# Optimization experiments

Measured on AMD Instinct MI355X. Metric: run time of the kernel, lower is better.

The kernel has to match this reference:

```python
"""One hybrid decoder layer with parallel head groups (Hymba-style integration).

The normalised residual stream feeds ONE combined input projection whose columns are
partitioned between two head groups:
  * group A (8 heads x 64): native sparse attention (compressed-block, gathered top-k
    selected-block and sliding-window branches, own K/V per branch, sigmoid gates),
  * group B (512 channels = 8 channel groups x 64): short gated convolution
    y = B * conv_w3(C * h),
and each group has its own SiLU gate path (Mamba-style widening). The gated group
outputs are concatenated and mapped back by ONE output projection, then added to x.

Inputs : x (BATCH, SEQ, D_MODEL) float32; every weight carries a leading DEPTH axis.
Output : (BATCH, SEQ, D_MODEL).
"""
import jax, jax.numpy as jnp
from jax import lax
import numpy as np

D_MODEL = 1024
BATCH = 8
SEQ = 4096
DEPTH = 1

D_MIX = D_MODEL
HEAD_DIM = 64
NSA_HEADS = 8
NSA_KV_HEADS = 2
NSA_GROUP = NSA_HEADS // NSA_KV_HEADS
D_NSA = NSA_HEADS * HEAD_DIM
D_KV = NSA_KV_HEADS * HEAD_DIM
D_CONV = D_MIX - D_NSA
CONV_WIDTH = 3
N_BRANCH = 3
ROPE_THETA = 500000.0
ROT_DIM = HEAD_DIM // 4
CMP_LEN = 32
CMP_STRIDE = 16
CMP_HIDDEN = 2 * HEAD_DIM
SEL_BLOCK = 64
SEL_TOPK = 16
WINDOW = 512
Q_BLOCK = 64
EPS = 1e-6
NEG_INF = -1e30
FORCE_SCORE = 1e9
SPLIT_SIZES = (D_NSA, 6 * D_KV, N_BRANCH * NSA_HEADS, D_NSA, D_CONV, D_CONV, D_CONV, D_CONV)
D_IN = sum(SPLIT_SIZES)
SPLIT_POINTS = tuple(int(v) for v in np.cumsum(SPLIT_SIZES)[:-1])


def rms_norm(x, w):
    xf = x.astype(jnp.float32)
    xf = xf * lax.rsqrt(jnp.mean(xf * xf, axis=-1, keepdims=True) + EPS)
    return (xf * w.astype(jnp.float32)).astype(x.dtype)


def apply_rope(x, pos):
    inv_freq = ROPE_THETA ** (-jnp.arange(0, ROT_DIM, 2, dtype=jnp.float32) / ROT_DIM)
    ang = pos.astype(jnp.float32)[:, None] * inv_freq[None, :]
    cos = jnp.cos(ang)[:, None, :]
    sin = jnp.sin(ang)[:, None, :]
    xr = x[..., :ROT_DIM].astype(jnp.float32)
    x1, x2 = xr[..., :ROT_DIM // 2], xr[..., ROT_DIM // 2:]
    rot = jnp.concatenate([x1 * cos - x2 * sin, x2 * cos + x1 * sin], axis=-1)
    return jnp.concatenate([rot.astype(x.dtype), x[..., ROT_DIM:]], axis=-1)


def masked_softmax(s, mask):
    p = jax.nn.softmax(jnp.where(mask, s, NEG_INF), axis=-1)
    return jnp.where(mask, p, 0.0)


def compress_blocks(kv, pos_emb, w1, b1, w2):
    B_, S_, G_, dh = kv.shape
    halves = kv.reshape(B_, S_ // CMP_STRIDE, CMP_STRIDE, G_, dh)
    blocks = jnp.concatenate([halves[:, :-1], halves[:, 1:]], axis=2)
    blocks = blocks + pos_emb[None, None, :, None, :]
    nc = blocks.shape[1]
    flat = jnp.moveaxis(blocks, 3, 2).reshape(B_, nc, G_, CMP_LEN * dh)
    hid = jax.nn.silu(jnp.einsum('bcgf,fh->bcgh', flat, w1) + b1)
    return jnp.einsum('bcgh,hd->bcgd', hid, w2)


def cmp_sel_overlap(nc, ns):
    cs = jnp.arange(nc) * CMP_STRIDE
    ce = cs + CMP_LEN
    ss = jnp.arange(ns) * SEL_BLOCK
    se = ss + SEL_BLOCK
    ov = jnp.clip(jnp.minimum(ce[:, None], se[None, :]) - jnp.maximum(cs[:, None], ss[None, :]), 0)
    return ov.astype(jnp.float32) / CMP_LEN


def hybrid_layer(x, norm_w, w_in, q_norm_w, k_norm_w, cmp_k_pos, cmp_k_w1, cmp_k_b1, cmp_k_w2,
                 cmp_v_pos, cmp_v_w1, cmp_v_b1, cmp_v_w2, conv_w, conv_b, w_out):
    B_, S_, _ = x.shape
    G, R, dh = NSA_KV_HEADS, NSA_GROUP, HEAD_DIM
    nc = S_ // CMP_STRIDE - 1
    ns = S_ // SEL_BLOCK
    n_sel = min(SEL_TOPK, ns)
    nqb = S_ // Q_BLOCK

    h = rms_norm(x, norm_w)
    proj = jnp.einsum('bsd,de->bse', h, w_in)
    q, kv_all, gate_logits, nsa_z, cv_h, cv_b, cv_c, cv_z = jnp.split(proj, SPLIT_POINTS, axis=-1)

    pos = jnp.arange(S_)
    q = apply_rope(rms_norm(q.reshape(B_, S_, NSA_HEADS, dh), q_norm_w), pos)
    k_c, v_c, k_s, v_s, k_w, v_w = [t.reshape(B_, S_, G, dh) for t in jnp.split(kv_all, 6, axis=-1)]
    cmp_end = jnp.arange(nc) * CMP_STRIDE + (CMP_LEN - 1)
    k_c = apply_rope(rms_norm(compress_blocks(k_c, cmp_k_pos, cmp_k_w1, cmp_k_b1, cmp_k_w2),
                              k_norm_w[0]), cmp_end)
    v_c = compress_blocks(v_c, cmp_v_pos, cmp_v_w1, cmp_v_b1, cmp_v_w2)
    k_s = apply_rope(rms_norm(k_s, k_norm_w[1]), pos)
    k_w = apply_rope(rms_norm(k_w, k_norm_w[2]), pos)
    k_sel_blk = k_s.reshape(B_, ns, SEL_BLOCK, G, dh).transpose(0, 3, 1, 2, 4)
    v_sel_blk = v_s.reshape(B_, ns, SEL_BLOCK, G, dh).transpose(0, 3, 1, 2, 4)
    pad = ((0, 0), (WINDOW, 0), (0, 0), (0, 0))
    k_w_pad = jnp.pad(k_w, pad)
    v_w_pad = jnp.pad(v_w, pad)
    overlap = cmp_sel_overlap(nc, ns)
    scale = HEAD_DIM ** -0.5
    b_ix = jnp.arange(B_)[:, None, None, None]
    g_ix = jnp.arange(G)[None, :, None, None]
    blk = jnp.arange(ns)
    tok_in_blk = jnp.arange(SEL_BLOCK)
    win_off = jnp.arange(Q_BLOCK + WINDOW)

    def query_block(args):
        qb, i = args
        t = i * Q_BLOCK + jnp.arange(Q_BLOCK)
        s_c = jnp.einsum('bgqrd,bcgd->bgqrc', qb, k_c).astype(jnp.float32) * scale
        p_c = masked_softmax(s_c, (cmp_end[None, :] <= t[:, None])[None, None, :, None, :])
        o_cmp = jnp.einsum('bgqrc,bcgd->bgqrd', p_c.astype(v_c.dtype), v_c)
        imp = jnp.einsum('bgqrc,cn->bgqn', p_c, overlap)
        cur = t[:, None] // SEL_BLOCK
        forced = (blk[None, :] == 0) | (blk[None, :] == cur) | (blk[None, :] == cur - 1)
        visible = blk[None, :] * SEL_BLOCK <= t[:, None]
        imp = jnp.where(forced, FORCE_SCORE, jnp.where(visible, imp, -1.0))
        _, idx = lax.top_k(imp, n_sel)
        k_g = k_sel_blk[b_ix, g_ix, idx]
        v_g = v_sel_blk[b_ix, g_ix, idx]
        s_s = jnp.einsum('bgqrd,bgqnld->bgqrnl', qb, k_g).astype(jnp.float32) * scale
        tok = idx[..., None] * SEL_BLOCK + tok_in_blk
        mask_s = tok <= t[None, None, :, None, None]
        n_tok = n_sel * SEL_BLOCK
        p_s = masked_softmax(s_s.reshape(B_, G, Q_BLOCK, R, n_tok),
                             mask_s.reshape(B_, G, Q_BLOCK, 1, n_tok))
        o_slc = jnp.einsum('bgqrm,bgqmd->bgqrd', p_s.astype(v_g.dtype),
                           v_g.reshape(B_, G, Q_BLOCK, n_tok, dh))
        start = i * Q_BLOCK
        k_wb = lax.dynamic_slice_in_dim(k_w_pad, start, Q_BLOCK + WINDOW, axis=1)
        v_wb = lax.dynamic_slice_in_dim(v_w_pad, start, Q_BLOCK + WINDOW, axis=1)
        key_pos = start - WINDOW + win_off
        mask_w = ((key_pos[None, :] <= t[:, None]) & (key_pos[None, :] > t[:, None] - WINDOW)
                  & (key_pos[None, :] >= 0))
        s_w = jnp.einsum('bgqrd,bkgd->bgqrk', qb, k_wb).astype(jnp.float32) * scale
        p_w = masked_softmax(s_w, mask_w[None, None, :, None, :])
        o_win = jnp.einsum('bgqrk,bkgd->bgqrd', p_w.astype(v_wb.dtype), v_wb)
        return o_cmp, o_slc, o_win

    q_blocks = q.reshape(B_, nqb, Q_BLOCK, G, R, dh).transpose(1, 0, 3, 2, 4, 5)
    o_cmp, o_slc, o_win = lax.map(query_block, (q_blocks, jnp.arange(nqb)))

    def unblock(o):
        return o.transpose(1, 0, 3, 2, 4, 5).reshape(B_, S_, NSA_HEADS, dh)

    gates = jax.nn.sigmoid(gate_logits.astype(jnp.float32)).astype(x.dtype)
    gates = gates.reshape(B_, S_, NSA_HEADS, N_BRANCH)
    o_nsa = (gates[..., 0:1] * unblock(o_cmp) + gates[..., 1:2] * unblock(o_slc)
             + gates[..., 2:3] * unblock(o_win))
    o_nsa = o_nsa.reshape(B_, S_, D_NSA) * jax.nn.silu(nsa_z)

    u = cv_c * cv_h
    conv = lax.conv_general_dilated(u, conv_w[:, None, :], window_strides=(1,),
                                    padding=[(CONV_WIDTH - 1, 0)],
                                    dimension_numbers=('NWC', 'WIO', 'NWC'),
                                    feature_group_count=D_CONV) + conv_b
    o_conv = cv_b * conv * jax.nn.silu(cv_z)

    mix = jnp.concatenate([o_nsa, o_conv], axis=-1)
    return x + jnp.einsum('bse,ed->bsd', mix, w_out)


def setup_inputs(seed: int = 0) -> dict:
    key = jax.random.key(seed)
    ks = jax.random.split(key, 17)
    L = DEPTH

    def nrm(k, shape, scale):
        return jax.random.normal(k, shape, jnp.float32) * scale

    f_in = CMP_LEN * HEAD_DIM
    return {
        "x": nrm(ks[0], (BATCH, SEQ, D_MODEL), 1.0),
        "norm_w": 1.0 + nrm(ks[1], (L, D_MODEL), 0.01),
        "w_in": nrm(ks[2], (L, D_MODEL, D_IN), D_MODEL ** -0.5),
        "q_norm_w": 1.0 + nrm(ks[3], (L, HEAD_DIM), 0.01),
        "k_norm_w": 1.0 + nrm(ks[4], (L, N_BRANCH, HEAD_DIM), 0.01),
        "cmp_k_pos": nrm(ks[5], (L, CMP_LEN, HEAD_DIM), 0.02),
        "cmp_k_w1": nrm(ks[6], (L, f_in, CMP_HIDDEN), f_in ** -0.5),
        "cmp_k_b1": nrm(ks[7], (L, CMP_HIDDEN), 0.01),
        "cmp_k_w2": nrm(ks[8], (L, CMP_HIDDEN, HEAD_DIM), CMP_HIDDEN ** -0.5),
        "cmp_v_pos": nrm(ks[9], (L, CMP_LEN, HEAD_DIM), 0.02),
        "cmp_v_w1": nrm(ks[10], (L, f_in, CMP_HIDDEN), f_in ** -0.5),
        "cmp_v_b1": nrm(ks[11], (L, CMP_HIDDEN), 0.01),
        "cmp_v_w2": nrm(ks[12], (L, CMP_HIDDEN, HEAD_DIM), CMP_HIDDEN ** -0.5),
        "conv_w": nrm(ks[13], (L, CONV_WIDTH, D_CONV), CONV_WIDTH ** -0.5),
        "conv_b": nrm(ks[14], (L, D_CONV), 0.01),
        "w_out": nrm(ks[15], (L, D_MIX, D_MODEL), D_MIX ** -0.5),
    }


def reference(x, norm_w, w_in, q_norm_w, k_norm_w, cmp_k_pos, cmp_k_w1, cmp_k_b1, cmp_k_w2,
              cmp_v_pos, cmp_v_w1, cmp_v_b1, cmp_v_w2, conv_w, conv_b, w_out):
    for l in range(DEPTH):
        x = hybrid_layer(x, norm_w[l], w_in[l], q_norm_w[l], k_norm_w[l], cmp_k_pos[l],
                         cmp_k_w1[l], cmp_k_b1[l], cmp_k_w2[l], cmp_v_pos[l], cmp_v_w1[l],
                         cmp_v_b1[l], cmp_v_w2[l], conv_w[l], conv_b[l], w_out[l])
    return x
```

## Files before the change

### kernel.hip

```cpp
#include <hip/hip_runtime.h>
#include <hip/hip_cooperative_groups.h>
#include <cstdio>
#include <cstdint>
namespace cg = cooperative_groups;

#ifndef FUSED
#define FUSED 1
#endif
#define REP0 1
#define REP1 1
#define REP2 1
#define REP3 1
#define REP4 1

#define DI __device__ __forceinline__
typedef unsigned short u16;
using bf16x8 = __attribute__((ext_vector_type(8))) short;
using s16x4 = __attribute__((ext_vector_type(4))) short;
using f32x4 = __attribute__((ext_vector_type(4))) float;
using f32x16 = __attribute__((ext_vector_type(16))) float;
using u32x4 = __attribute__((ext_vector_type(4))) unsigned;
using u32x2 = __attribute__((ext_vector_type(2))) unsigned;
typedef __bf16 bf2_t __attribute__((ext_vector_type(2)));
typedef float fl2_t __attribute__((ext_vector_type(2)));

constexpr int NTHREADS = 512;
constexpr int SEQ = 4096, DM = 1024, DIN = 3864, NROWS = 32768;
constexpr int LDK = 1088;
constexpr float EPS = 1e-6f;
constexpr float QSCALE = 0.125f * 1.4426950408889634f;
constexpr int SMEM_BYTES = 148480;

__constant__ float c_invf[8] = {1.0f, 0.1939227432012558f, 0.03760603070259094f, 0.007292664609849453f,
                                0.0014142135623842478f, 0.00027424818836152554f, 5.3182957344688475e-05f, 1.0313385246263351e-05f};

DI unsigned cvtpk(float lo, float hi) {
  fl2_t f = {lo, hi};
  bf2_t b = __builtin_convertvector(f, bf2_t);
  return __builtin_bit_cast(unsigned, b);
}
DI u16 f2bf(float x) { return (u16)(cvtpk(x, 0.f) & 0xffffu); }
DI float bf2f(u16 v) { return __uint_as_float(((unsigned)v) << 16); }
DI float bflo(unsigned v) { return __uint_as_float(v << 16); }
DI float bfhi(unsigned v) { return __uint_as_float(v & 0xffff0000u); }
DI float sigmoidf_(float v) { return __builtin_amdgcn_rcpf(1.0f + __builtin_amdgcn_exp2f(-1.4426950408889634f * v)); }
DI float siluf_(float v) { return v * __builtin_amdgcn_rcpf(1.0f + __builtin_amdgcn_exp2f(-1.4426950408889634f * v)); }
DI void glds16(const void* g, unsigned lds_base) {
  unsigned sv;
  asm volatile("s_mov_b32 %0, m0\n\ts_mov_b32 m0, %2\n\ts_nop 0\n\tglobal_load_lds_dwordx4 %1, off\n\ts_mov_b32 m0, %0" : "=&s"(sv) : "v"(g), "s"(lds_base) : "memory");
}
#define MFMA16(a, b, c) __builtin_amdgcn_mfma_f32_16x16x32_bf16((a), (b), (c), 0, 0, 0)
#define MFMA32(a, b, c) __builtin_amdgcn_mfma_f32_32x32x16_bf16((a), (b), (c), 0, 0, 0)

struct Params {
  const float *x, *norm_w, *w_in, *q_norm_w, *k_norm_w, *ck_pos, *ck_w1, *ck_b1, *ck_w2, *cv_pos, *cv_w1, *cv_b1, *cv_w2, *conv_w, *conv_b, *w_out;
  float* out;
  char* ws;
};
constexpr size_t al256(size_t v) { return (v + 255) & ~(size_t)255; }
constexpr size_t OFF_xb = 0;
DI u16* ws_xb(const Params& p) { return (u16*)(p.ws + OFF_xb); }
constexpr size_t OFF_winT = OFF_xb + al256((size_t)NROWS * LDK * 2);
DI u16* ws_winT(const Params& p) { return (u16*)(p.ws + OFF_winT); }
constexpr size_t OFF_woutT = OFF_winT + al256((size_t)4096 * LDK * 2);
DI u16* ws_woutT(const Params& p) { return (u16*)(p.ws + OFF_woutT); }
constexpr size_t OFF_w1kT = OFF_woutT + al256((size_t)1024 * LDK * 2);
DI u16* ws_w1kT(const Params& p) { return (u16*)(p.ws + OFF_w1kT); }
constexpr size_t OFF_w1vT = OFF_w1kT + al256((size_t)128 * 2048 * 2);
DI u16* ws_w1vT(const Params& p) { return (u16*)(p.ws + OFF_w1vT); }
constexpr size_t OFF_w2kT = OFF_w1vT + al256((size_t)128 * 2048 * 2);
DI u16* ws_w2kT(const Params& p) { return (u16*)(p.ws + OFF_w2kT); }
constexpr size_t OFF_w2vT = OFF_w2kT + al256((size_t)64 * 128 * 2);
DI u16* ws_w2vT(const Params& p) { return (u16*)(p.ws + OFF_w2vT); }
constexpr size_t OFF_Q = OFF_w2vT + al256((size_t)64 * 128 * 2);
DI u16* ws_Q(const Params& p) { return (u16*)(p.ws + OFF_Q); }
constexpr size_t OFF_Ks = OFF_Q + al256((size_t)NROWS * 512 * 2);
DI u16* ws_Ks(const Params& p) { return (u16*)(p.ws + OFF_Ks); }
constexpr size_t OFF_Kw = OFF_Ks + al256((size_t)16 * 4096 * 64 * 2);
DI u16* ws_Kw(const Params& p) { return (u16*)(p.ws + OFF_Kw); }
constexpr size_t OFF_Vst = OFF_Kw + al256((size_t)16 * 4096 * 64 * 2);
DI u16* ws_Vst(const Params& p) { return (u16*)(p.ws + OFF_Vst); }
constexpr size_t OFF_Vwt = OFF_Vst + al256((size_t)16 * 4096 * 64 * 2);
DI u16* ws_Vwt(const Params& p) { return (u16*)(p.ws + OFF_Vwt); }
constexpr size_t OFF_kcraw = OFF_Vwt + al256((size_t)16 * 4096 * 64 * 2);
DI u16* ws_kcraw(const Params& p) { return (u16*)(p.ws + OFF_kcraw); }
constexpr size_t OFF_vcraw = OFF_kcraw + al256((size_t)16 * 4096 * 64 * 2 + 4096);
DI u16* ws_vcraw(const Params& p) { return (u16*)(p.ws + OFF_vcraw); }
constexpr size_t OFF_Kc = OFF_vcraw + al256((size_t)16 * 4096 * 64 * 2 + 4096);
DI u16* ws_Kc(const Params& p) { return (u16*)(p.ws + OFF_Kc); }
constexpr size_t OFF_Vct = OFF_Kc + al256((size_t)16 * 256 * 64 * 2);
DI u16* ws_Vct(const Params& p) { return (u16*)(p.ws + OFF_Vct); }
constexpr size_t OFF_zs = OFF_Vct + al256((size_t)16 * 256 * 64 * 2);
DI u16* ws_zs(const Params& p) { return (u16*)(p.ws + OFF_zs); }
constexpr size_t OFF_cvb = OFF_zs + al256((size_t)NROWS * 512 * 2);
DI u16* ws_cvb(const Params& p) { return (u16*)(p.ws + OFF_cvb); }
constexpr size_t OFF_mix = OFF_cvb + al256((size_t)NROWS * 2048 * 2);
DI u16* ws_mix(const Params& p) { return (u16*)(p.ws + OFF_mix); }
constexpr size_t OFF_rs = OFF_mix + al256((size_t)NROWS * LDK * 2);
DI float* ws_rs(const Params& p) { return (float*)(p.ws + OFF_rs); }
constexpr size_t OFF_ckpart = OFF_rs + al256((size_t)NROWS * 4);
DI float* ws_ckpart(const Params& p) { return (float*)(p.ws + OFF_ckpart); }
constexpr size_t OFF_rope = OFF_ckpart + al256((size_t)16 * 128 * 4);
DI float* ws_rope(const Params& p) { return (float*)(p.ws + OFF_rope); }
constexpr size_t OFF_gates = OFF_rope + al256((size_t)4096 * 8 * 2 * 4);
DI float* ws_gates(const Params& p) { return (float*)(p.ws + OFF_gates); }
constexpr size_t OFF_counter = OFF_gates + al256((size_t)NROWS * 24 * 4);
DI unsigned* ws_counter(const Params& p) { return (unsigned*)(p.ws + OFF_counter); }
constexpr size_t WS_TOTAL = OFF_counter + al256((size_t)256);


DI void transpose_tile(const float* __restrict__ src, u16* __restrict__ dst, int K, int N, const float* __restrict__ scale, int kt, int nt, char* smem, int ldd) {
  float* tile = (float*)smem;
  const int tid = threadIdx.x;
#pragma unroll
  for (int i = 0; i < 8; ++i) {
    const int kk = i * 8 + (tid >> 6), nn = tid & 63, n = nt * 64 + nn, k = kt * 64 + kk;
    float v = (n < N) ? src[(size_t)k * N + n] : 0.f;
    if (scale) v *= scale[k];
    tile[kk * 65 + nn] = v;
  }
  __syncthreads();
#pragma unroll
  for (int i = 0; i < 8; ++i) {
    const int nn = i * 8 + (tid >> 6), kk = tid & 63;
    dst[(size_t)(nt * 64 + nn) * ldd + kt * 64 + kk] = f2bf(tile[kk * 65 + nn]);
  }
  __syncthreads();
}

__device__ void phase_prep(const Params& p, char* smem, int bid, int nb) {
  int tid_ = threadIdx.x; asm volatile("" : "+v"(tid_));
  const int tid = tid_, lane = tid & 63, wid = __builtin_amdgcn_readfirstlane(tid >> 6);
  constexpr int J_X = 1024, J_TW = 1024, J_TO = 256, J_T1 = 64, J_T2 = 2, J_CK = 16, J_ROPE = 64;
  constexpr int TOTAL = J_X + J_TW + J_TO + 2 * J_T1 + 2 * J_T2 + J_CK + J_ROPE;
  if (bid == 0 && tid < 8) ws_counter(p)[tid] = 0u;
  for (int j = bid; j < TOTAL; j += nb) {
    int jj = j;
    if (jj < J_X) {
      const int row0 = jj * 32 + wid * 4;
      float4 v[4][4]; float ss[4];
#pragma unroll
      for (int r = 0; r < 4; ++r) {
        const float4* xr = (const float4*)(p.x + (size_t)(row0 + r) * DM);
#pragma unroll
        for (int i = 0; i < 4; ++i) v[r][i] = xr[i * 64 + lane];
      }
#pragma unroll
      for (int r = 0; r < 4; ++r) {
        float a = 0.f;
#pragma unroll
        for (int i = 0; i < 4; ++i) a += v[r][i].x * v[r][i].x + v[r][i].y * v[r][i].y + v[r][i].z * v[r][i].z + v[r][i].w * v[r][i].w;
#pragma unroll
        for (int o = 32; o >= 1; o >>= 1) a += __shfl_xor(a, o);
        ss[r] = a;
      }
#pragma unroll
      for (int r = 0; r < 4; ++r) {
        if (lane == 0) ws_rs(p)[row0 + r] = rsqrtf(ss[r] * (1.0f / DM) + EPS);
#pragma unroll
        for (int i = 0; i < 4; ++i) {
          u32x2 o; o[0] = cvtpk(v[r][i].x, v[r][i].y); o[1] = cvtpk(v[r][i].z, v[r][i].w);
          const int rr_ = row0 + r;
          *(u32x2*)(ws_xb(p) + ((size_t)((rr_ >> 8) * 16 + i * 4 + (lane >> 4)) * 256 + (rr_ & 255)) * 64 + (lane & 15) * 4) = o;
        }
      }
      continue;
    }
    jj -= J_X;
    if (jj < J_TW) { transpose_tile(p.w_in, ws_winT(p), 1024, DIN, p.norm_w, jj & 15, jj >> 4, smem, LDK); continue; }
    jj -= J_TW;
    if (jj < J_TO) { transpose_tile(p.w_out, ws_woutT(p), 1024, 1024, nullptr, jj & 15, jj >> 4, smem, LDK); continue; }
    jj -= J_TO;
    if (jj < J_T1) { transpose_tile(p.ck_w1, ws_w1kT(p), 2048, 128, nullptr, jj & 31, jj >> 5, smem, 2048); continue; }
    jj -= J_T1;
    if (jj < J_T1) { transpose_tile(p.cv_w1, ws_w1vT(p), 2048, 128, nullptr, jj & 31, jj >> 5, smem, 2048); continue; }
    jj -= J_T1;
    if (jj < J_T2) { transpose_tile(p.ck_w2, ws_w2kT(p), 128, 64, nullptr, jj, 0, smem, 128); continue; }
    jj -= J_T2;
    if (jj < J_T2) { transpose_tile(p.cv_w2, ws_w2vT(p), 128, 64, nullptr, jj, 0, smem, 128); continue; }
    jj -= J_T2;
    if (jj < J_CK) {
      const int which = jj >> 3, chunk = jj & 7, hh = tid & 127, sub = tid >> 7;
      const float* pos = which ? p.cv_pos : p.ck_pos;
      const float* w1 = which ? p.cv_w1 : p.ck_w1;
      float acc = 0.f;
      const int f0 = chunk * 256 + sub * 64;
      float pv_[64], wv_[64];
#pragma unroll
      for (int f = 0; f < 64; ++f) { pv_[f] = pos[f0 + f]; wv_[f] = w1[(size_t)(f0 + f) * 128 + hh]; }
#pragma unroll
      for (int f = 0; f < 64; ++f) acc += pv_[f] * wv_[f];
      float* red = (float*)smem;
      red[sub * 128 + hh] = acc;
      __syncthreads();
      if (tid < 128) ws_ckpart(p)[(which * 8 + chunk) * 128 + tid] = red[tid] + red[128 + tid] + red[256 + tid] + red[384 + tid];
      __syncthreads();
      continue;
    }
    jj -= J_CK;
    {
      const int idx = jj * 512 + tid, pos = idx >> 3, fi = idx & 7;
      const float ang = (float)pos * c_invf[fi];
      float s, c; sincosf(ang, &s, &c);
      ws_rope(p)[idx * 2] = c; ws_rope(p)[idx * 2 + 1] = s;
    }
  }
}

DI int kimg_off(int row, int d) { return row * 64 + (((d >> 3) ^ ((row >> 1) & 7)) * 8) + (d & 7); }
DI int vimg_off(int d, int key) {
  const int kp = (key & ~12) | ((key & 4) << 1) | ((key & 8) >> 1);
  return d * 64 + (((kp >> 3) ^ ((d >> 1) & 7)) * 8) + (kp & 7);
}

constexpr int G_ASZ = 256 * 128, G_BSZ = 256 * 128, G_STAGE = G_ASZ + G_BSZ;
constexpr int G_ROPE = 2 * G_STAGE, G_RS = G_ROPE + 256 * 64;
static_assert(G_RS + 1024 <= SMEM_BYTES, "GEMM LDS layout exceeds the dynamic LDS size");
#define WAIT_VM(n) asm volatile("s_waitcnt vmcnt(" #n ")" ::: "memory")

template <int EPI>
__device__ void gemm_phase(const Params& p, char* smem, int bid, int nb) {
  constexpr int NT = EPI == 0 ? 16 : 4;
  constexpr int MT = 128;
  const u16* __restrict__ A = EPI == 0 ? ws_xb(p) : ws_mix(p);
  const u16* __restrict__ Bt = EPI == 0 ? ws_winT(p) : ws_woutT(p);
  int tid_ = threadIdx.x; asm volatile("" : "+v"(tid_));
  const int tid = tid_, lane = tid & 63, wid = __builtin_amdgcn_readfirstlane(tid >> 6), fr = lane & 15, fq = lane >> 4;
  const int wr = wid >> 2, wc = wid & 3;
  const bool xmap = (nb == 256);
  const int xcd = bid & 7, li = bid >> 3;
  const int ntiles = xmap ? (EPI == 0 ? 8 : 2) : (MT * NT - bid + nb - 1) / nb;
  auto tile_of = [&](int ti, int& m0, int& n0) {
    if (xmap) {
      const int sg = ti * 8 + xcd;
      if (EPI == 0) { m0 = ((sg >> 1) * 4 + (li >> 3)) * 256; n0 = ((sg & 1) * 8 + (li & 7)) * 256; }
      else { m0 = (sg * 8 + (li >> 2)) * 256; n0 = (li & 3) * 256; }
    } else { const int tile = bid + ti * nb; const int mt = tile / NT; m0 = mt * 256; n0 = (tile - mt * NT) * 256; }
  };
  const int nsteps = ntiles * 16;
  const unsigned lds0 = (unsigned)(uintptr_t)smem;
  const int gsw = (lane & 7) ^ ((wid & 1) * 4 + (lane >> 4));
  const int grow = wid * 8 + (lane >> 3);
  auto issue = [&](int step, int stage) {
    int m0, n0; tile_of(step >> 4, m0, n0);
    const int kt = step & 15;
    const u16* ag = EPI == 0 ? A + ((size_t)((m0 >> 8) * 16 + kt) * 256 + grow) * 64 + gsw * 8 : A + (size_t)(m0 + grow) * LDK + kt * 64 + gsw * 8;
    const size_t astep = EPI == 0 ? (size_t)64 * 64 : (size_t)64 * LDK;
    const int brow = EPI == 0 ? ((grow & ~31) | ((grow & 0x0C) << 1) | ((grow & 0x10) >> 2) | (grow & 3)) : grow;
    const u16* bg_ = Bt + (size_t)(n0 + brow) * LDK + kt * 64 + gsw * 8;
    const unsigned dst = (unsigned)__builtin_amdgcn_readfirstlane((int)(lds0 + stage * G_STAGE + wid * 1024));
#pragma unroll
    for (int i = 0; i < 4; ++i) glds16(ag + i * astep, dst + i * 8192);
#pragma unroll
    for (int i = 0; i < 4; ++i) glds16(bg_ + (size_t)i * 64 * LDK, dst + G_ASZ + i * 8192);
    if (EPI == 0 && kt == 8) {
      const int t0 = m0 & 4095;
      const unsigned sd = (unsigned)__builtin_amdgcn_readfirstlane((int)(lds0 + G_ROPE + wid * 1024));
      glds16(ws_rope(p) + (size_t)t0 * 16 + tid * 4, sd);
      glds16(ws_rope(p) + (size_t)t0 * 16 + (512 + tid) * 4, sd + 8192);
      if (wid == 0) glds16(ws_rs(p) + m0 + lane * 4, lds0 + G_RS);
    }
// ... 405 lines not shown
        } \
        _Pragma("unroll") for (int ks = 0; ks < 4; ++ks) S0 = MFMA32(kf0[ks], qf[ks], S0);     \
        _Pragma("unroll") for (int ks = 0; ks < 4; ++ks) S1 = MFMA32(kf1[ks], qf[ks], S1); \
      } \
        \
      if (MASKED) { \
        _Pragma("unroll") for (int r = 0; r < 16; ++r) { \
          const int off = (r & 3) + 8 * (r >> 2); \
          S0[r] = (off > lo_rel && off <= hi_rel) ? S0[r] : NINF; \
          S1[r] = (off + 32 > lo_rel && off + 32 <= hi_rel) ? S1[r] : NINF; \
        } \
      } \
      float ps0 = 0.f, ps1 = 0.f; \
      bf16x8 vfa[4]; \
      _Pragma("unroll") for (int kk = 0; kk < 2; ++kk) \
        _Pragma("unroll") for (int dr = 0; dr < 2; ++dr) vfa[kk * 2 + dr] = *(const bf16x8*)(vb + (32 * dr + c32) * 128 + (((2 * kk + h) ^ ksw) * 16)); \
      _Pragma("unroll") for (int r = 0; r < 16; ++r) { S0[r] = __builtin_amdgcn_exp2f(S0[r]); ps0 += S0[r]; } \
      _Pragma("unroll") for (int kk = 0; kk < 2; ++kk) { \
        u32x4 pw; \
        _Pragma("unroll") for (int e = 0; e < 4; ++e) pw[e] = cvtpk(S0[8 * kk + 2 * e], S0[8 * kk + 2 * e + 1]); \
        const bf16x8 pf = __builtin_bit_cast(bf16x8, pw); \
        O0 = MFMA32(vfa[kk * 2], pf, O0); O1 = MFMA32(vfa[kk * 2 + 1], pf, O1); \
      } \
      __builtin_amdgcn_sched_group_barrier(0x100, 12, 0);     \
      __builtin_amdgcn_sched_group_barrier(0x008, 4, 0);      \
      _Pragma("unroll") for (int q_ = 0; q_ < 4; ++q_) { __builtin_amdgcn_sched_group_barrier(0x008, 1, 0); __builtin_amdgcn_sched_group_barrier(0x002, 9, 0); }     \
      __builtin_amdgcn_sched_barrier(0); \
      _Pragma("unroll") for (int r = 0; r < 16; ++r) { S1[r] = __builtin_amdgcn_exp2f(S1[r]); ps1 += S1[r]; } \
      _Pragma("unroll") for (int kk = 0; kk < 2; ++kk) { \
        u32x4 pw; \
        _Pragma("unroll") for (int e = 0; e < 4; ++e) pw[e] = cvtpk(S1[8 * kk + 2 * e], S1[8 * kk + 2 * e + 1]); \
        const bf16x8 pf = __builtin_bit_cast(bf16x8, pw); \
        const bf16x8 va0 = *(const bf16x8*)(vb + c32 * 128 + (((2 * (kk + 2) + h) ^ ksw) * 16)), va1 = *(const bf16x8*)(vb + (32 + c32) * 128 + (((2 * (kk + 2) + h) ^ ksw) * 16)); \
        O0 = MFMA32(va0, pf, O0); O1 = MFMA32(va1, pf, O1); \
      } \
      __builtin_amdgcn_sched_barrier(0); \
      oscale = 1.0f; \
      if (mode != 1) l_run += ps0 + ps1; \
      if (mode != 1 && chk) {                    \
        float mxp = fmaxf(fmaxf(S0[0], S0[1]), S1[0]); \
        mxp = fmaxf(fmaxf(mxp, S1[1]), S0[2]); \
        _Pragma("unroll") for (int r = 2; r < 16; r += 2) { \
          if (r > 2) mxp = fmaxf(fmaxf(mxp, S0[r]), S1[r - 1]); \
          mxp = fmaxf(fmaxf(mxp, S0[r + 1]), S1[r]); \
        } \
        mxp = fmaxf(mxp, S1[15]); \
        mxp = fmaxf(mxp, __shfl_xor(mxp, 32));            \
        const bool mv = (m_run == NINF) ? (mxp > 0.f) : (mxp > 256.0f); \
        const float m_new = bflo(cvtpk(m_use + __builtin_amdgcn_logf(mxp), 0.f));       \
        const float alpha = mv ? __builtin_amdgcn_exp2f(m_use - m_new) : 1.0f; \
        m_run = mv ? m_new : m_run; \
        l_run *= alpha; \
        oscale = alpha; \
      } \
      if ((MASKED) && mode == 1 && need_sel) {               \
        const int tt = base >> 6; \
        _Pragma("unroll") for (int kr = 0; kr < 2; ++kr) \
          _Pragma("unroll") for (int rg = 0; rg < 4; ++rg) { \
            float pv[4]; \
            _Pragma("unroll") for (int e = 0; e < 4; ++e) { \
              float v = (kr ? S1[rg * 4 + e] : S0[rg * 4 + e]) * inv_l; \
              v += __shfl_xor(v, 1); v += __shfl_xor(v, 2); \
              pv[e] = v; \
            } \
            if (hd == 0) { \
              const int nblk = tt * 16 + 8 * kr + 2 * rg + h; \
              impa[tl * 65 + nblk] = pv[0] + pv[1] + pv[2] + 0.5f * pv[3]; \
              impb[tl * 65 + nblk] = 0.5f * pv[3]; \
            } \
          } \
      } } while (0)
      if (full) ATT_BODY(false); else ATT_BODY(true);
#undef ATT_BODY
      if (n == ntc - 1) {
        const float lt = l_run + __shfl_xor(l_run, 32);
        inv_l = lt > 0.f ? 1.0f / lt : 0.f;
        oscale = 0.f;
      } else if (n == 2 * ntc - 1) {
        if (need_sel) {
          __syncthreads();
          const int tk = tid >> 3, nb0 = (tid & 7) * 8;
          float myv[8];
#pragma unroll
          for (int e = 0; e < 8; ++e) {
            const int nn = nb0 + e;
            const bool forced = (nn == 0) || (nn == i) || (nn == i - 1);
            float v = -1.0f;
            if (nn <= i) v = impa[tk * 65 + nn] + (nn > 0 ? impb[tk * 65 + nn - 1] : 0.f);
            if (forced) v = 1e9f;
            myv[e] = v;
            vals[tk * 65 + nn] = v;
          }
          __syncthreads();
          int cnt[8];
#pragma unroll
          for (int e = 0; e < 8; ++e) cnt[e] = 0;
          for (int mm = 0; mm < 64; ++mm) {
            const float vm = vals[tk * 65 + mm];
#pragma unroll
            for (int e = 0; e < 8; ++e) cnt[e] += (vm > myv[e] || (vm == myv[e] && mm < nb0 + e)) ? 1 : 0;
          }
          unsigned bits = 0;
#pragma unroll
          for (int e = 0; e < 8; ++e) bits |= (cnt[e] < 16 ? 1u : 0u) << e;
          unsigned wlo = (tid & 7) < 4 ? bits << (8 * (tid & 7)) : 0u;
          unsigned whi = (tid & 7) >= 4 ? bits << (8 * ((tid & 7) - 4)) : 0u;
          wlo |= __shfl_xor(wlo, 1); wlo |= __shfl_xor(wlo, 2); wlo |= __shfl_xor(wlo, 4);
          whi |= __shfl_xor(whi, 1); whi |= __shfl_xor(whi, 2); whi |= __shfl_xor(whi, 4);
          if ((tid & 7) == 0) { selm[tk * 2] = wlo; selm[tk * 2 + 1] = whi; }
          __syncthreads();
          sel_lo = selm[tl * 2]; sel_hi = selm[tl * 2 + 1];
        }
        {
          const float wgt = g0 * inv_l * oscale;
#pragma unroll
          for (int r = 0; r < 16; ++r) { fl[r * 64] = wgt * O0[r]; fl[(16 + r) * 64] = wgt * O1[r]; }
          m_run = NINF; l_run = 0.f; oscale = 0.f;
        }
      } else if (n == 2 * ntc + nsl - 1) {
        const float lt = l_run + __shfl_xor(l_run, 32);
        const float wgt = g1 * (lt > 0.f ? 1.0f / lt : 0.f) * oscale;
#pragma unroll
        for (int r = 0; r < 16; ++r) { fl[r * 64] += wgt * O0[r]; fl[(16 + r) * 64] += wgt * O1[r]; }
        m_run = NINF; l_run = 0.f; oscale = 0.f;
      }
    }
#undef TILE_PTRS
#undef TISSUE
    {
      const float lt = l_run + __shfl_xor(l_run, 32);
      const float wgt = g2 * (lt > 0.f ? 1.0f / lt : 0.f) * oscale;
      const size_t rowo = (size_t)(b * 4096 + t);
      const u16* zp = ws_zs(p) + rowo * 512 + (g * 4 + hd) * 64;
      u16* mp = ws_mix(p) + rowo * LDK + (g * 4 + hd) * 64;
#pragma unroll
      for (int dr = 0; dr < 2; ++dr)
#pragma unroll
        for (int rg = 0; rg < 4; ++rg) {
          const int d = 32 * dr + 8 * rg + 4 * h;
          const u32x2 zv = *(const u32x2*)(zp + d);
          const float f0 = fl[(dr * 16 + rg * 4 + 0) * 64] + wgt * (dr ? O1[rg * 4 + 0] : O0[rg * 4 + 0]);
          const float f1 = fl[(dr * 16 + rg * 4 + 1) * 64] + wgt * (dr ? O1[rg * 4 + 1] : O0[rg * 4 + 1]);
          const float f2 = fl[(dr * 16 + rg * 4 + 2) * 64] + wgt * (dr ? O1[rg * 4 + 2] : O0[rg * 4 + 2]);
          const float f3 = fl[(dr * 16 + rg * 4 + 3) * 64] + wgt * (dr ? O1[rg * 4 + 3] : O0[rg * 4 + 3]);
          u32x2 o;
          o[0] = cvtpk(f0 * bflo(zv[0]), f1 * bfhi(zv[0]));
          o[1] = cvtpk(f2 * bflo(zv[1]), f3 * bfhi(zv[1]));
          *(u32x2*)(mp + d) = o;
        }
    }
  }
}

#if FUSED
extern "C" __global__ void __launch_bounds__(NTHREADS) hybrid_fwd(Params p) {
  extern __shared__ __attribute__((aligned(16))) char smem[];
  cg::grid_group grid = cg::this_grid();
  const int bid = blockIdx.x, nb = gridDim.x;
  for (int r = 0; r < REP0; ++r) { phase_prep(p, smem, bid, nb); grid.sync(); }
  for (int r = 0; r < REP1; ++r) { gemm_phase<0>(p, smem, bid, nb); grid.sync(); }
  for (int r = 0; r < REP2; ++r) { phase_cmp_conv(p, smem, bid, nb); grid.sync(); }
  for (int r = 0; r < REP3; ++r) { phase_attn(p, smem, bid, nb, r); grid.sync(); }
  for (int r = 0; r < REP4; ++r) { gemm_phase<1>(p, smem, bid, nb); }
}
#else
template <int PH>
__global__ void __launch_bounds__(NTHREADS) phase_kernel(Params p) {
  extern __shared__ __attribute__((aligned(16))) char smem[];
  const int bid = blockIdx.x, nb = gridDim.x;
  if constexpr (PH == 0) phase_prep(p, smem, bid, nb);
  if constexpr (PH == 1) gemm_phase<0>(p, smem, bid, nb);
  if constexpr (PH == 2) phase_cmp_conv(p, smem, bid, nb);
  if constexpr (PH == 3) phase_attn(p, smem, bid, nb, 0);
  if constexpr (PH == 4) gemm_phase<1>(p, smem, bid, nb);
}
#endif

extern "C" void kernel_launch(void* const* d_in, const int* in_sizes, int n_in, void* d_out, int out_size, void* d_ws, size_t ws_size, hipStream_t stream) {
  Params p{};
  p.x = (const float*)d_in[0]; p.norm_w = (const float*)d_in[1]; p.w_in = (const float*)d_in[2]; p.q_norm_w = (const float*)d_in[3];
  p.k_norm_w = (const float*)d_in[4]; p.ck_pos = (const float*)d_in[5]; p.ck_w1 = (const float*)d_in[6]; p.ck_b1 = (const float*)d_in[7];
  p.ck_w2 = (const float*)d_in[8]; p.cv_pos = (const float*)d_in[9]; p.cv_w1 = (const float*)d_in[10]; p.cv_b1 = (const float*)d_in[11];
  p.cv_w2 = (const float*)d_in[12]; p.conv_w = (const float*)d_in[13]; p.conv_b = (const float*)d_in[14]; p.w_out = (const float*)d_in[15];
  p.out = (float*)d_out;
  p.ws = (char*)d_ws;
  const size_t off = WS_TOTAL;
  if (off > ws_size) { fprintf(stderr, "kernel_launch: workspace too small (%zu > %zu)\n", off, ws_size); return; }

#if FUSED
  static int grid_blocks = 0;
  if (!grid_blocks) {
    int dev = 0, cus = 0, per_cu = 0;
    hipGetDevice(&dev);
    hipDeviceGetAttribute(&cus, hipDeviceAttributeMultiprocessorCount, dev);
    hipFuncSetAttribute((const void*)hybrid_fwd, hipFuncAttributeMaxDynamicSharedMemorySize, SMEM_BYTES);
    hipOccupancyMaxActiveBlocksPerMultiprocessor(&per_cu, (const void*)hybrid_fwd, NTHREADS, SMEM_BYTES);
    if (per_cu < 1) per_cu = 1;
    grid_blocks = cus * per_cu;
  }
  void* args[] = {&p};
  hipError_t e = hipLaunchCooperativeKernel((const void*)hybrid_fwd, dim3(grid_blocks), dim3(NTHREADS), args, SMEM_BYTES, stream);
  if (e != hipSuccess) fprintf(stderr, "cooperative launch failed: %s (grid %d)\n", hipGetErrorString(e), grid_blocks);
#else
  static int attr_set = 0;
  if (!attr_set) {
    (void)hipFuncSetAttribute((const void*)phase_kernel<0>, hipFuncAttributeMaxDynamicSharedMemorySize, SMEM_BYTES);
    (void)hipFuncSetAttribute((const void*)phase_kernel<1>, hipFuncAttributeMaxDynamicSharedMemorySize, SMEM_BYTES);
    (void)hipFuncSetAttribute((const void*)phase_kernel<2>, hipFuncAttributeMaxDynamicSharedMemorySize, SMEM_BYTES);
    (void)hipFuncSetAttribute((const void*)phase_kernel<3>, hipFuncAttributeMaxDynamicSharedMemorySize, SMEM_BYTES);
    (void)hipFuncSetAttribute((const void*)phase_kernel<4>, hipFuncAttributeMaxDynamicSharedMemorySize, SMEM_BYTES);
    attr_set = 1;
  }
  const int G = 256;
  phase_kernel<0><<<G, NTHREADS, SMEM_BYTES, stream>>>(p);
  phase_kernel<1><<<G, NTHREADS, SMEM_BYTES, stream>>>(p);
  phase_kernel<2><<<G, NTHREADS, SMEM_BYTES, stream>>>(p);
  phase_kernel<3><<<G, NTHREADS, SMEM_BYTES, stream>>>(p);
  phase_kernel<4><<<G, NTHREADS, SMEM_BYTES, stream>>>(p);
#endif
}
```

Measured before the change: 1.071 ms.

## Replace cooperative grid.sync with hierarchical per-XCD atomic barrier

Adds a custom two-level grid barrier: blocks first arrive on a per-XCD counter, then one representative per XCD arrives on a top-level counter. It replaces three of the four cg grid.sync calls. The aim is to cut cross-die atomic traffic and the latency of the cooperative-groups barrier on the multi-XCD MI355X. The change also adds a hipMemsetAsync before each launch, extra shared memory, and timeout-based spin escapes, which could break correctness if a barrier ever times out.

```diff
diff --git a/kernel.hip b/kernel.hip
--- a/kernel.hip
+++ b/kernel.hip
@@ -106,7 +106,9 @@
 DI float* ws_gates(const Params& p) { return (float*)(p.ws + OFF_gates); }
 constexpr size_t OFF_counter = OFF_gates + al256((size_t)NROWS * 24 * 4);
 DI unsigned* ws_counter(const Params& p) { return (unsigned*)(p.ws + OFF_counter); }
-constexpr size_t WS_TOTAL = OFF_counter + al256((size_t)256);
+constexpr size_t OFF_bar = OFF_counter + al256((size_t)256);
+DI unsigned* ws_bar(const Params& p) { return (unsigned*)(p.ws + OFF_bar); }
+constexpr size_t WS_TOTAL = OFF_bar + al256((size_t)3456 * 4);
 
 
 DI void transpose_tile(const float* __restrict__ src, u16* __restrict__ dst, int K, int N, const float* __restrict__ scale, int kt, int nt, char* smem, int ldd) {
@@ -818,15 +820,88 @@
   }
 }
 
+#define XB_TMO      128
+#define XB_XCNT(j)  (256  + 64 * (j))
+#define XB_XSUB(j)  (1280 + 64 * (j))
+#define XB_XGEN(j)  (2304 + 64 * (j))
+#define XB_TOP      3328
+#define XB_TOPGEN   3392
+#define XCD_BAR_WORDS 3456
+#define XB_SPIN_CAP (1u << 18)
+#define LAS __attribute__((address_space(3)))
+
+__device__ __forceinline__ unsigned xb_ld(unsigned* p)              { return __hip_atomic_load(p, __ATOMIC_RELAXED, __HIP_MEMORY_SCOPE_AGENT); }
+__device__ __forceinline__ unsigned xb_add(unsigned* p, unsigned v) { return __hip_atomic_fetch_add(p, v, __ATOMIC_RELAXED, __HIP_MEMORY_SCOPE_AGENT); }
+__device__ __forceinline__ unsigned xb_xcc_id() { return (unsigned)__builtin_amdgcn_s_getreg((3 << 11) | 20) & 0xFu; }
+#define XB_SPIN(cond, bar) do { unsigned _sp = 0; while (cond) { __builtin_amdgcn_s_sleep(1); \
+    if ((++_sp & 255u) == 0u) { if (xb_ld(&(bar)[XB_TMO])) break; if (_sp > XB_SPIN_CAP) { atomicAdd(&(bar)[XB_TMO], 1u); break; } } } } while (0)
+
+struct XcdBarrier {
+    unsigned* bar; unsigned x;
+    volatile LAS unsigned* st;
+};
+
+__device__ __forceinline__ XcdBarrier xcd_barrier_post(unsigned* bar, volatile LAS unsigned* st) {
+    XcdBarrier b; b.bar = bar; b.x = xb_xcc_id(); b.st = st;
+    if (threadIdx.x == 0) (void)xb_add(&bar[XB_XCNT(b.x)], 1u);
+    return b;
+}
+__device__ __forceinline__ void xcd_barrier_complete(unsigned* bar, unsigned x, unsigned& nloc, unsigned& nx) {
+    const unsigned G = gridDim.x * gridDim.y * gridDim.z;
+    unsigned sum, cnt, mine, sp = 0u;
+    for (;;) {
+        sum = 0u; cnt = 0u; mine = 0u;
+#pragma unroll
+        for (unsigned j = 0; j < 16; ++j) { const unsigned c = xb_ld(&bar[XB_XCNT(j)]); sum += c; cnt += (c > 0u) ? 1u : 0u; mine = (j == x) ? c : mine; }
+        if (sum == G) break;
+        __builtin_amdgcn_s_sleep(1);
+        if ((++sp & 255u) == 0u) { if (xb_ld(&bar[XB_TMO])) break; if (sp > XB_SPIN_CAP) { atomicAdd(&bar[XB_TMO], 1u); break; } }
+    }
+    nloc = mine > 0u ? mine : 1u; nx = cnt > 0u ? cnt : 1u;
+}
+
+__device__ __forceinline__ void xcd_barrier(const XcdBarrier& b) {
+    asm volatile("s_waitcnt vmcnt(0)" ::: "memory");
+    __syncthreads();
+    if (threadIdx.x == 0) {
+        unsigned* bar = b.bar;
+        __builtin_amdgcn_s_waitcnt(0);
+        unsigned nloc = b.st[0], nx = b.st[1];
+        if (nloc == 0u) { xcd_barrier_complete(bar, b.x, nloc, nx); b.st[0] = nloc; b.st[1] = nx; }
+        const unsigned old = xb_add(&bar[XB_XSUB(b.x)], 1u);
+        const unsigned gen = old / nloc;
+        if (old + 1u == (gen + 1u) * nloc) {
+            __builtin_amdgcn_fence(__ATOMIC_RELEASE, "agent");
+            asm volatile("s_waitcnt vmcnt(0)" ::: "memory");
+            const unsigned og = xb_add(&bar[XB_TOP], 1u);
+            const unsigned tg = og / nx;
+            if (og + 1u == (tg + 1u) * nx) xb_add(&bar[XB_TOPGEN], 1u);
+            else XB_SPIN(xb_ld(&bar[XB_TOPGEN]) == tg, bar);
+            __builtin_amdgcn_fence(__ATOMIC_ACQUIRE, "agent");
+            xb_add(&bar[XB_XGEN(b.x)], 1u);
+            asm volatile("s_waitcnt vmcnt(0)" ::: "memory");
+        } else {
+            XB_SPIN(xb_ld(&bar[XB_XGEN(b.x)]) == gen, bar);
+            __builtin_amdgcn_fence(__ATOMIC_ACQUIRE, "agent");
+            asm volatile("s_waitcnt vmcnt(0)" ::: "memory");
+        }
+    }
+    __syncthreads();
+}
+
+
 #if FUSED
 extern "C" __global__ void __launch_bounds__(NTHREADS) hybrid_fwd(Params p) {
   extern __shared__ __attribute__((aligned(16))) char smem[];
   cg::grid_group grid = cg::this_grid();
   const int bid = blockIdx.x, nb = gridDim.x;
+  if (threadIdx.x < 4) ((volatile unsigned*)(smem + SMEM_BYTES))[threadIdx.x] = 0u;
+  __syncthreads();
+  XcdBarrier xb = xcd_barrier_post(ws_bar(p), (volatile LAS unsigned*)(smem + SMEM_BYTES));
   for (int r = 0; r < REP0; ++r) { phase_prep(p, smem, bid, nb); grid.sync(); }
-  for (int r = 0; r < REP1; ++r) { gemm_phase<0>(p, smem, bid, nb); grid.sync(); }
-  for (int r = 0; r < REP2; ++r) { phase_cmp_conv(p, smem, bid, nb); grid.sync(); }
-  for (int r = 0; r < REP3; ++r) { phase_attn(p, smem, bid, nb, r); grid.sync(); }
+  for (int r = 0; r < REP1; ++r) { gemm_phase<0>(p, smem, bid, nb); xcd_barrier(xb); }
+  for (int r = 0; r < REP2; ++r) { phase_cmp_conv(p, smem, bid, nb); xcd_barrier(xb); }
+  for (int r = 0; r < REP3; ++r) { phase_attn(p, smem, bid, nb, r); xcd_barrier(xb); }
   for (int r = 0; r < REP4; ++r) { gemm_phase<1>(p, smem, bid, nb); }
 }
 #else
@@ -859,13 +934,14 @@
     int dev = 0, cus = 0, per_cu = 0;
     hipGetDevice(&dev);
     hipDeviceGetAttribute(&cus, hipDeviceAttributeMultiprocessorCount, dev);
-    hipFuncSetAttribute((const void*)hybrid_fwd, hipFuncAttributeMaxDynamicSharedMemorySize, SMEM_BYTES);
-    hipOccupancyMaxActiveBlocksPerMultiprocessor(&per_cu, (const void*)hybrid_fwd, NTHREADS, SMEM_BYTES);
+    hipFuncSetAttribute((const void*)hybrid_fwd, hipFuncAttributeMaxDynamicSharedMemorySize, SMEM_BYTES + 16);
+    hipOccupancyMaxActiveBlocksPerMultiprocessor(&per_cu, (const void*)hybrid_fwd, NTHREADS, SMEM_BYTES + 16);
     if (per_cu < 1) per_cu = 1;
     grid_blocks = cus * per_cu;
   }
+  (void)hipMemsetAsync((char*)d_ws + OFF_bar, 0, (size_t)3456 * 4, stream);
   void* args[] = {&p};
-  hipError_t e = hipLaunchCooperativeKernel((const void*)hybrid_fwd, dim3(grid_blocks), dim3(NTHREADS), args, SMEM_BYTES, stream);
+  hipError_t e = hipLaunchCooperativeKernel((const void*)hybrid_fwd, dim3(grid_blocks), dim3(NTHREADS), args, SMEM_BYTES + 16, stream);
   if (e != hipSuccess) fprintf(stderr, "cooperative launch failed: %s (grid %d)\n", hipGetErrorString(e), grid_blocks);
 #else
   static int attr_set = 0;
```

Result: faster. 1.015 ms (-5.3%).
